# Performance work log

Measured on AMD Instinct MI355X. Metric: run time of the kernel, lower is better.

The kernel has to match this reference:

```python
"""Hybrid bidirectional encoder trunk: 4 pre-norm residual layers over a 2-D token grid.

Even layers: one combined input projection partitioned into two parallel head groups,
  A = differential attention (partial rotary, theta 500000) and
  B = grouped-query attention with per-head RMS-normalised q/k and 2-D axial rotary.
  Both sweep all keys in 128-query blocks; outputs are concatenated into one output projection.
Odd layers: C = 2-D neighbourhood attention (min(8,ROWS) x 16 clamped window, K/V gathered
  per grid-row block, learned per-head 2-D relative bias), one in/out projection.
Every layer: gated ConvFFN (centred depthwise conv, width 3, between up-projection and SiLU),
then a per-layer input embedding p[i] projected to D_MODEL and gated by sigmoid(residual).
Final RMSNorm.

Inputs: x (BATCH, SEQ, D_MODEL), p (DEPTH, BATCH, SEQ, 256), plus parameters.
Output: (BATCH, SEQ, D_MODEL).
"""
import math
import jax, jax.numpy as jnp
from jax import lax

D_MODEL = 1024
BATCH = 4
SEQ = 8192
DEPTH = 4

HEAD_DIM = 64
A_HEADS = 4
B_Q_HEADS = 8
B_KV_HEADS = 2
C_HEADS = 16
ROT_DIM = HEAD_DIM // 4
ROPE_THETA = 500000.0
AXIAL_THETA = 10000.0
GRID_W = 64
NA_KH = 8
NA_KW = 16
Q_BLOCK = 128
D_FF = 2816
CONV_W = 3
PLE_DIM = 256
EPS = 1e-6

N_EVEN = (DEPTH + 1) // 2
N_ODD = DEPTH // 2
A_QK = A_HEADS * 2 * HEAD_DIM
A_V = A_HEADS * 2 * HEAD_DIM
B_Q = B_Q_HEADS * HEAD_DIM
B_KV = B_KV_HEADS * HEAD_DIM
EVEN_IN = 2 * A_QK + A_V + B_Q + 2 * B_KV
EVEN_SPLITS = [A_QK, 2 * A_QK, 2 * A_QK + A_V, 2 * A_QK + A_V + B_Q, 2 * A_QK + A_V + B_Q + B_KV]
EVEN_MIX = A_V + B_Q
C_IN = 3 * C_HEADS * HEAD_DIM
C_MIX = C_HEADS * HEAD_DIM


def rms_norm(x, g):
    xf = x.astype(jnp.float32)
    y = xf * lax.rsqrt(jnp.mean(xf * xf, axis=-1, keepdims=True) + EPS)
    return (y * g.astype(jnp.float32)).astype(x.dtype)


def rotary(x, pos, theta):
    d = x.shape[-1]
    half = d // 2
    inv = theta ** (-jnp.arange(half, dtype=jnp.float32) / half)
    ang = pos.astype(jnp.float32)[:, None] * inv[None, :]
    shp = (1, x.shape[1]) + (1,) * (x.ndim - 3) + (half,)
    cos = jnp.cos(ang).reshape(shp)
    sin = jnp.sin(ang).reshape(shp)
    xf = x.astype(jnp.float32)
    x1, x2 = xf[..., :half], xf[..., half:]
    return jnp.concatenate([x1 * cos - x2 * sin, x2 * cos + x1 * sin], axis=-1).astype(x.dtype)


def partial_rope(x, pos):
    return jnp.concatenate([rotary(x[..., :ROT_DIM], pos, ROPE_THETA), x[..., ROT_DIM:]], axis=-1)


def axial_rope(x, row, col):
    half = x.shape[-1] // 2
    return jnp.concatenate([rotary(x[..., :half], row, AXIAL_THETA),
                            rotary(x[..., half:], col, AXIAL_THETA)], axis=-1)


def to_blocks(t):
    b, s = t.shape[:2]
    return jnp.moveaxis(t.reshape((b, s // Q_BLOCK, Q_BLOCK) + t.shape[2:]), 1, 0)


def from_blocks(t):
    t = jnp.moveaxis(t, 0, 1)
    return t.reshape((t.shape[0], t.shape[1] * t.shape[2]) + t.shape[3:])


def diff_attention(q, k, v, lam):
    scale = HEAD_DIM ** -0.5

    def block(qb):
        s = jnp.einsum('bqhjd,bkhjd->bhjqk', qb, k).astype(jnp.float32) * scale
        pr = jax.nn.softmax(s, axis=-1)
        w = (pr[:, :, 0] - lam * pr[:, :, 1]).astype(v.dtype)
        return jnp.einsum('bhqk,bkhe->bqhe', w, v)

    return from_blocks(lax.map(block, to_blocks(q)))


def gqa_attention(q, k, v):
    scale = HEAD_DIM ** -0.5

    def block(qb):
        s = jnp.einsum('bqgrd,bkgd->bgrqk', qb, k).astype(jnp.float32) * scale
        pr = jax.nn.softmax(s, axis=-1).astype(v.dtype)
        return jnp.einsum('bgrqk,bkgd->bqgrd', pr, v)

    return from_blocks(lax.map(block, to_blocks(q)))


def neighbourhood_attention(q, k, v, bias_table):
    b, s, h, d = q.shape
    rows = s // GRID_W
    kh = min(NA_KH, rows)
    kw = NA_KW
    scale = d ** -0.5
    qg = q.reshape(b, rows, GRID_W, h, d)
    kg = k.reshape(b, rows, GRID_W, h, d)
    vg = v.reshape(b, rows, GRID_W, h, d)
    r_idx = jnp.arange(rows, dtype=jnp.int32)
    row_start = jnp.clip(r_idx - kh // 2, 0, rows - kh)
    cols = jnp.arange(GRID_W, dtype=jnp.int32)
    col_start = jnp.clip(cols - kw // 2, 0, GRID_W - kw)
    col_valid = (cols[None, :] >= col_start[:, None]) & (cols[None, :] < col_start[:, None] + kw)
    dc_idx = jnp.clip(cols[None, :] - cols[:, None] + NA_KW - 1, 0, 2 * NA_KW - 2)

    def row_block(args):
        r, rs, qr = args
        kr = lax.dynamic_slice_in_dim(kg, rs, kh, axis=1)
        vr = lax.dynamic_slice_in_dim(vg, rs, kh, axis=1)
        sc = jnp.einsum('bqhd,bjkhd->bhqjk', qr, kr).astype(jnp.float32) * scale
        dr_idx = rs + jnp.arange(kh, dtype=jnp.int32) - r + NA_KH - 1
        bias = bias_table[:, dr_idx[None, :, None], dc_idx[:, None, :]]
        sc = sc + bias.astype(jnp.float32)[None]
        sc = jnp.where(col_valid[:, None, :], sc, -jnp.inf)
        pr = jax.nn.softmax(sc, axis=(-2, -1)).astype(vr.dtype)
        return jnp.einsum('bhqjk,bjkhd->bqhd', pr, vr)

    out = lax.map(row_block, (r_idx, row_start, jnp.moveaxis(qg, 1, 0)))
    return jnp.moveaxis(out, 0, 1).reshape(b, s, h * d)


def even_mixer(h, w_in, lq1, lk1, lq2, lk2, subln, q_norm, k_norm, w_out, lam_init, pos, row, col):
    b, s, _ = h.shape
    a_q, a_k, a_v, b_q, b_k, b_v = jnp.split(h @ w_in, EVEN_SPLITS, axis=-1)
    a_q = partial_rope(a_q.reshape(b, s, 2 * A_HEADS, HEAD_DIM), pos).reshape(b, s, A_HEADS, 2, HEAD_DIM)
    a_k = partial_rope(a_k.reshape(b, s, 2 * A_HEADS, HEAD_DIM), pos).reshape(b, s, A_HEADS, 2, HEAD_DIM)
    a_v = a_v.reshape(b, s, A_HEADS, 2 * HEAD_DIM)
    f32 = jnp.float32
    lam = (jnp.exp(jnp.sum(lq1.astype(f32) * lk1.astype(f32)))
           - jnp.exp(jnp.sum(lq2.astype(f32) * lk2.astype(f32))) + lam_init)
    a_o = rms_norm(diff_attention(a_q, a_k, a_v, lam), subln) * (1.0 - lam_init)
    b_q = axial_rope(rms_norm(b_q.reshape(b, s, B_Q_HEADS, HEAD_DIM), q_norm), row, col)
    b_k = axial_rope(rms_norm(b_k.reshape(b, s, B_KV_HEADS, HEAD_DIM), k_norm), row, col)
    b_q = b_q.reshape(b, s, B_KV_HEADS, B_Q_HEADS // B_KV_HEADS, HEAD_DIM)
    b_v = b_v.reshape(b, s, B_KV_HEADS, HEAD_DIM)
    b_o = gqa_attention(b_q, b_k, b_v)
    mix = jnp.concatenate([a_o.reshape(b, s, A_V), b_o.reshape(b, s, B_Q)], axis=-1)
    return mix @ w_out


def odd_mixer(h, w_in, rel_bias, w_out):
    b, s, _ = h.shape
    q, k, v = jnp.split((h @ w_in).reshape(b, s, 3, C_HEADS, HEAD_DIM), 3, axis=2)
    o = neighbourhood_attention(q[:, :, 0], k[:, :, 0], v[:, :, 0], rel_bias)
    return o @ w_out


def conv_ffn(h, w_up, conv_w, conv_b, w_down):
    u = h @ w_up
    up = jnp.pad(u, ((0, 0), (1, 1), (0, 0)))
    u = up[:, :-2] * conv_w[0] + up[:, 1:-1] * conv_w[1] + up[:, 2:] * conv_w[2] + conv_b
    gate, val = jnp.split(u, 2, axis=-1)
    return (jax.nn.silu(gate) * val) @ w_down


def setup_inputs(seed: int = 0) -> dict:
    key = jax.random.key(seed)
    ks = jax.random.split(key, 26)
    nrm = lambda k, shape, scale: jax.random.normal(k, shape, jnp.float32) * scale
    gain = lambda k, shape: 1.0 + 0.02 * jax.random.normal(k, shape, jnp.float32)
    return {
        "x": nrm(ks[0], (BATCH, SEQ, D_MODEL), 1.0),
        "p": nrm(ks[1], (DEPTH, BATCH, SEQ, PLE_DIM), 1.0),
        "attn_norm": gain(ks[2], (DEPTH, D_MODEL)),
        "w_in_ab": nrm(ks[3], (N_EVEN, D_MODEL, EVEN_IN), D_MODEL ** -0.5),
        "lambda_q1": nrm(ks[4], (N_EVEN, HEAD_DIM), 0.1),
        "lambda_k1": nrm(ks[5], (N_EVEN, HEAD_DIM), 0.1),
        "lambda_q2": nrm(ks[6], (N_EVEN, HEAD_DIM), 0.1),
        "lambda_k2": nrm(ks[7], (N_EVEN, HEAD_DIM), 0.1),
        "a_subln": gain(ks[8], (N_EVEN, 2 * HEAD_DIM)),
        "b_q_norm": gain(ks[9], (N_EVEN, HEAD_DIM)),
        "b_k_norm": gain(ks[10], (N_EVEN, HEAD_DIM)),
        "w_out_ab": nrm(ks[11], (N_EVEN, EVEN_MIX, D_MODEL), EVEN_MIX ** -0.5),
        "w_in_c": nrm(ks[12], (N_ODD, D_MODEL, C_IN), D_MODEL ** -0.5),
        "c_rel_bias": nrm(ks[13], (N_ODD, C_HEADS, 2 * NA_KH - 1, 2 * NA_KW - 1), 0.02),
        "w_out_c": nrm(ks[14], (N_ODD, C_MIX, D_MODEL), C_MIX ** -0.5),
        "ffn_norm": gain(ks[15], (DEPTH, D_MODEL)),
        "w_ffn_up": nrm(ks[16], (DEPTH, D_MODEL, 2 * D_FF), D_MODEL ** -0.5),
        "ffn_conv_w": nrm(ks[17], (DEPTH, CONV_W, 2 * D_FF), CONV_W ** -0.5),
        "ffn_conv_b": nrm(ks[18], (DEPTH, 2 * D_FF), 0.02),
        "w_ffn_down": nrm(ks[19], (DEPTH, D_FF, D_MODEL), D_FF ** -0.5),
        "ple_norm": gain(ks[20], (DEPTH, D_MODEL)),
        "w_ple_gate": nrm(ks[21], (DEPTH, D_MODEL, D_MODEL), D_MODEL ** -0.5),
        "w_ple_proj": nrm(ks[22], (DEPTH, PLE_DIM, D_MODEL), PLE_DIM ** -0.5),
        "final_norm": gain(ks[23], (D_MODEL,)),
    }


def reference(x, p, attn_norm, w_in_ab, lambda_q1, lambda_k1, lambda_q2, lambda_k2, a_subln,
              b_q_norm, b_k_norm, w_out_ab, w_in_c, c_rel_bias, w_out_c, ffn_norm, w_ffn_up,
              ffn_conv_w, ffn_conv_b, w_ffn_down, ple_norm, w_ple_gate, w_ple_proj, final_norm):
    s = x.shape[1]
    pos = jnp.arange(s, dtype=jnp.int32)
    row = pos // GRID_W
    col = pos % GRID_W
    for i in range(DEPTH):
        j = i // 2
        h = rms_norm(x, attn_norm[i])
        if i % 2 == 0:
            lam_init = 0.8 - 0.6 * math.exp(-0.3 * i)
            y = even_mixer(h, w_in_ab[j], lambda_q1[j], lambda_k1[j], lambda_q2[j], lambda_k2[j],
                           a_subln[j], b_q_norm[j], b_k_norm[j], w_out_ab[j], lam_init, pos, row, col)
        else:
            y = odd_mixer(h, w_in_c[j], c_rel_bias[j], w_out_c[j])
        x = x + y
        x = x + conv_ffn(rms_norm(x, ffn_norm[i]), w_ffn_up[i], ffn_conv_w[i], ffn_conv_b[i], w_ffn_down[i])
        gate = jax.nn.sigmoid(rms_norm(x, ple_norm[i]) @ w_ple_gate[i])
        x = x + gate * (p[i] @ w_ple_proj[i])
    return rms_norm(x, final_norm)
```

## Files before the change

kernel.hip:

```cpp
#include <hip/hip_runtime.h>
#include <hip/hip_cooperative_groups.h>
#include <cstdio>
#include <cmath>
#include <cstdint>
namespace cg = cooperative_groups;

typedef unsigned short bf16_t;
typedef short bf16x8 __attribute__((ext_vector_type(8)));
typedef float f32x16 __attribute__((ext_vector_type(16)));
typedef float f32x4 __attribute__((ext_vector_type(4)));
typedef float f32x2 __attribute__((ext_vector_type(2)));
typedef unsigned u32x4 __attribute__((ext_vector_type(4)));
typedef unsigned u32x2 __attribute__((ext_vector_type(2)));
typedef __bf16 bf16v2 __attribute__((ext_vector_type(2)));

#define DI __device__ __forceinline__

constexpr int T_TOK = 32768, SEQ = 8192, DM = 1024, DFF = 2816, PLE = 256;
constexpr float EPS = 1e-6f;
constexpr float QSCALE = 0.125f * 1.4426950408889634f;
constexpr float LOG2E = 1.4426950408889634f;
constexpr int NTHREADS = 512;
constexpr int LROW = 144;
constexpr int GT_BYTES = 256 * LROW;
// ... 91 lines not shown
    for (int i = blockIdx.x * NTHREADS + tidx(); i < 8192 + 128; i += gridDim.x * NTHREADS) {
        float sn, cs;
        if (i < 8192) {
#pragma unroll
            for (int k = 0; k < 8; ++k) { const float ang = (float)i * P.inv_a[k]; sincos_acc(ang, sn, cs); ra[i * 8 + k] = (f32x2){cs, sn}; }
        } else {
            const int q = i - 8192;
#pragma unroll
            for (int k = 0; k < 16; ++k) { const float ang = (float)q * P.inv_b[k]; sincos_acc(ang, sn, cs); rb[q * 16 + k] = (f32x2){cs, sn}; }
        }
    }
}

DI void phase_x0(const float* __restrict__ src, bf16_t* __restrict__ dst, float* __restrict__ ssq) {
    const int lane = tidx() & 63, wv = blockIdx.x * 8 + (tidx() >> 6), nw = gridDim.x * 8;
    for (int row = wv; row < T_TOK; row += nw) {
        const float* sp = src + (size_t)row * DM; f32x4 v[4]; float ss = 0.f;
#pragma unroll
        for (int i = 0; i < 4; ++i) { v[i] = *(const f32x4*)(sp + (i * 64 + lane) * 4); ss += v[i][0] * v[i][0] + v[i][1] * v[i][1] + v[i][2] * v[i][2] + v[i][3] * v[i][3]; }
#pragma unroll
        for (int o = 32; o >= 1; o >>= 1) ss += __shfl_xor(ss, o);
#pragma unroll
        for (int i = 0; i < 4; ++i) { u32x2 w; w.x = pk2(v[i][0], v[i][1]); w.y = pk2(v[i][2], v[i][3]); *(u32x2*)(dst + (size_t)row * DM + (i * 64 + lane) * 4) = w; }
        if (lane < 16) ssq[(size_t)lane * T_TOK + row] = lane == 0 ? ss : 0.f;
    }
}
DI float rstd_of(float ssq) { return __builtin_amdgcn_rsqf(ssq * (1.0f / DM) + EPS); }
DI float* wave_rstd_table(const float* __restrict__ ssqp, int tok0w, const char* xtra, int lane) {
    float* tbl = (float*)(xtra + 4096) + (tidx() >> 6) * 128;
    {
        const float* p = ssqp + tok0w + 2 * lane;
        f32x2 a[16];
#pragma unroll
        for (int i = 0; i < 16; ++i) a[i] = *(const f32x2*)(p + (size_t)i * T_TOK);
        const f32x2 t = (((a[0] + a[1]) + (a[2] + a[3])) + ((a[4] + a[5]) + (a[6] + a[7]))) + (((a[8] + a[9]) + (a[10] + a[11])) + ((a[12] + a[13]) + (a[14] + a[15])));
        *(f32x2*)(tbl + 2 * lane) = (f32x2){rstd_of(t.x), rstd_of(t.y)};
    }
    return tbl;
}

DI void phase_norm(const float* __restrict__ src, const float* __restrict__ g, bf16_t* __restrict__ dst) {
    const int lane = tidx() & 63, wv = blockIdx.x * 8 + (tidx() >> 6), nw = gridDim.x * 8;
    f32x4 gv[4];
#pragma unroll
    for (int i = 0; i < 4; ++i) gv[i] = *(const f32x4*)(g + (i * 64 + lane) * 4);
    for (int row = wv; row < T_TOK; row += nw) {
        const float* s = src + (size_t)row * DM; f32x4 v[4]; float ss = 0.f;
#pragma unroll
        for (int i = 0; i < 4; ++i) { v[i] = *(const f32x4*)(s + (i * 64 + lane) * 4); ss += v[i][0] * v[i][0] + v[i][1] * v[i][1] + v[i][2] * v[i][2] + v[i][3] * v[i][3]; }
#pragma unroll
        for (int o = 32; o >= 1; o >>= 1) ss += __shfl_xor(ss, o);
        const float rs = __builtin_amdgcn_rsqf(ss * (1.0f / DM) + EPS);
#pragma unroll
        for (int i = 0; i < 4; ++i) { u32x2 w; w.x = pk2(v[i][0] * rs * gv[i][0], v[i][1] * rs * gv[i][1]); w.y = pk2(v[i][2] * rs * gv[i][2], v[i][3] * rs * gv[i][3]); *(u32x2*)(dst + (size_t)row * DM + (i * 64 + lane) * 4) = w; }
    }
}
DI void phase_final_norm(float* __restrict__ x, const float* __restrict__ g) {
    const int lane = tidx() & 63, wv = blockIdx.x * 8 + (tidx() >> 6), nw = gridDim.x * 8;
    f32x4 gv[4];
#pragma unroll
    for (int i = 0; i < 4; ++i) gv[i] = *(const f32x4*)(g + (i * 64 + lane) * 4);
    for (int row = wv; row < T_TOK; row += nw) {
        float* s = x + (size_t)row * DM; f32x4 v[4]; float ss = 0.f;
#pragma unroll
        for (int i = 0; i < 4; ++i) { v[i] = *(const f32x4*)(s + (i * 64 + lane) * 4); ss += v[i][0] * v[i][0] + v[i][1] * v[i][1] + v[i][2] * v[i][2] + v[i][3] * v[i][3]; }
#pragma unroll
        for (int o = 32; o >= 1; o >>= 1) ss += __shfl_xor(ss, o);
        const float rs = __builtin_amdgcn_rsqf(ss * (1.0f / DM) + EPS);
#pragma unroll
        for (int i = 0; i < 4; ++i) *(f32x4*)(s + (i * 64 + lane) * 4) = v[i] * rs * gv[i];
    }
}
DI void phase_cvt_p(const float* __restrict__ src, bf16_t* __restrict__ dst) {
    const size_t n4 = (size_t)T_TOK * PLE / 4;
    for (size_t i = (size_t)blockIdx.x * NTHREADS + tidx(); i < n4; i += (size_t)gridDim.x * NTHREADS) {
        const f32x4 v = *(const f32x4*)(src + i * 4); u32x2 w; w.x = pk2(v[0], v[1]); w.y = pk2(v[2], v[3]); *(u32x2*)(dst + i * 4) = w;
    }
}

template <class Epi, bool SWP>
DI void gemm_tile(char* lds, const bf16_t* __restrict__ A, int lda, const bf16_t* __restrict__ Bt, int K, int tok0, int col0, const Epi& epi) {
    const int tid = tidx(), lane = tid & 63, wid = __builtin_amdgcn_readfirstlane(tid >> 6), wm = wid & 1, wn = wid >> 1, r = lane & 31, h = lane >> 5;
    const int lrow = tid >> 3, lkc = tid & 7;
    const char* abase = (const char*)(A + (size_t)tok0 * lda); const char* bbase = (const char*)(Bt + (size_t)col0 * K);
    const unsigned voa = (unsigned)(lrow * lda + lkc * 8) * 2u, vob = (unsigned)(lrow * K + lkc * 8) * 2u;
    const int lw = lrow * LROW + lkc * 16;
    int lwa[4];
#pragma unroll
    for (int i = 0; i < 4; ++i) {
        if (Epi::PERM_TOK) { const int gr = lrow + 64 * i, tau = gr & 127; lwa[i] = ((gr & 128) + (tau & 3) * 32 + (tau >> 2)) * LROW + lkc * 16; }
        else lwa[i] = lw + 64 * i * LROW;
    }
    u32x4 ra[4], rb[4];
#pragma unroll
    for (int i = 0; i < 4; ++i) { ra[i] = *(const u32x4*)(abase + (size_t)(64 * i) * lda * 2 + voa); rb[i] = *(const u32x4*)(bbase + (size_t)(64 * i) * K * 2 + vob); }
    epi.tile_prologue(lds, col0, tid);
    f32x16 acc[2][4];
#pragma unroll
    for (int a = 0; a < 2; ++a)
#pragma unroll
        for (int b = 0; b < 4; ++b)
#pragma unroll
            for (int i = 0; i < 16; ++i) acc[a][b][i] = 0.f;
#pragma unroll
    for (int i = 0; i < 4; ++i) { *(u32x4*)(lds + lwa[i]) = ra[i]; *(u32x4*)(lds + GT_BYTES + lw + 64 * i * LROW) = rb[i]; }
    __syncthreads();
    const int nk = K / 64;
    if (nk > 1) {
#pragma unroll
        for (int i = 0; i < 4; ++i) { ra[i] = *(const u32x4*)(abase + ((size_t)(64 * i) * lda + 64) * 2 + voa); rb[i] = *(const u32x4*)(bbase + ((size_t)(64 * i) * K + 64) * 2 + vob); }
    }
#define GBAR() do { asm volatile("s_waitcnt lgkmcnt(0)" ::: "memory"); __builtin_amdgcn_s_barrier(); asm volatile("" ::: "memory"); __builtin_amdgcn_sched_barrier(0); } while (0)
    const int grp = wid >> 2;
    if (grp == 1) GBAR();
#pragma unroll 1
    for (int kt = 0; kt < nk; ++kt) {
        const bool more = kt + 1 < nk, more2 = kt + 2 < nk;
        const char* sa = lds + (kt & 1) * 2 * GT_BYTES + (wm * 128 + r) * LROW + h * 16;
        const char* sb = lds + (kt & 1) * 2 * GT_BYTES + GT_BYTES + (wn * 64 + r) * LROW + h * 16;
        bf16x8 wf[2][2], xf[2][4];
#pragma unroll 1
        for (int hs = 0; hs < 2; ++hs) {
#pragma unroll
            for (int q = 0; q < 2; ++q) {
#pragma unroll
                for (int fb = 0; fb < 2; ++fb) wf[q][fb] = *(const bf16x8*)(sb + fb * 32 * LROW + (2 * hs + q) * 32);
#pragma unroll
                for (int tb = 0; tb < 4; ++tb) xf[q][tb] = *(const bf16x8*)(sa + tb * 32 * LROW + (2 * hs + q) * 32);
            }
            if (hs == 1 && more) {
                char* d = lds + ((kt + 1) & 1) * 2 * GT_BYTES;
                int tl = tidx();
                const int lrow2 = tl >> 3, lkc2 = tl & 7;
#pragma unroll
                for (int i = 0; i < 4; ++i) {
                    int oa;
                    if (Epi::PERM_TOK) { const int gr = lrow2 + 64 * i, tau = gr & 127; oa = ((gr & 128) + (tau & 3) * 32 + (tau >> 2)) * LROW + lkc2 * 16; }
                    else oa = (lrow2 + 64 * i) * LROW + lkc2 * 16;
                    *(u32x4*)(d + oa) = ra[i]; *(u32x4*)(d + GT_BYTES + (lrow2 + 64 * i) * LROW + lkc2 * 16) = rb[i];
                }
                if (more2) {
                    const unsigned voa2 = (unsigned)(lrow2 * lda + lkc2 * 8) * 2u, vob2 = (unsigned)(lrow2 * K + lkc2 * 8) * 2u;
#pragma unroll
                    for (int i = 0; i < 4; ++i) { ra[i] = *(const u32x4*)(abase + ((size_t)(64 * i) * lda + (kt + 2) * 64) * 2 + voa2); rb[i] = *(const u32x4*)(bbase + ((size_t)(64 * i) * K + (kt + 2) * 64) * 2 + vob2); }
                }
            }
            GBAR();
            __builtin_amdgcn_s_setprio(1);
#pragma unroll
            for (int q = 0; q < 2; ++q)
#pragma unroll
                for (int fb = 0; fb < 2; ++fb)
#pragma unroll
                    for (int tb = 0; tb < 4; ++tb) acc[fb][tb] = SWP ? mfma32(wf[q][fb], xf[q][tb], acc[fb][tb]) : mfma32(xf[q][tb], wf[q][fb], acc[fb][tb]);
            __builtin_amdgcn_s_setprio(0);
            GBAR();
        }
    }
    if (grp == 0) GBAR();
#undef GBAR
    char* sreg = lds + wid * SREG_BYTES;
    if (SWP) epi.swp(acc, tok0 + wm * 128, col0 + wn * 64, r, h, sreg, lds + 4 * GT_BYTES); else epi.nsw(acc, tok0 + wm * 128, col0 + wn * 64, r, h, sreg, lds + 4 * GT_BYTES);
    if (Epi::STAGED) __syncthreads();
}

template <class Epi>
DI void gemm_phase(char* lds, const bf16_t* A, int lda, const bf16_t* Bt, int K, int N, const Epi& epi, int vbid) {
    const int nN = N / 256;
    const int wn = __builtin_amdgcn_readfirstlane(tidx() >> 7);
    const int G = gridDim.x, bid = vbid;
    if ((G & 7) == 0) {
        const int x = bid & 7, per = G >> 3, nq = 16 * nN;
        for (int q = bid >> 3; q < nq; q += per) {
            const int tok0 = (16 * x + (q & 7) + 8 * (q / (8 * nN))) * 256, col0 = ((q >> 3) % nN) * 256;
            if (!Epi::HAS_NSW || epi.swapped(col0 + wn * 64)) gemm_tile<Epi, true>(lds, A, lda, Bt, K, tok0, col0, epi);
            else gemm_tile<Epi, false>(lds, A, lda, Bt, K, tok0, col0, epi);
        }
    } else {
        const int nU = (T_TOK / 256) * nN;
        for (int u = bid; u < nU; u += G) {
            const int tok0 = (u / nN) * 256, col0 = (u % nN) * 256;
            if (!Epi::HAS_NSW || epi.swapped(col0 + wn * 64)) gemm_tile<Epi, true>(lds, A, lda, Bt, K, tok0, col0, epi);
            else gemm_tile<Epi, false>(lds, A, lda, Bt, K, tok0, col0, epi);
        }
    }
}

DI void st_bf4(bf16_t* p, float a, float b, float c, float d) { u32x2 w; w.x = pk2(a, b); w.y = pk2(c, d); *(u32x2*)p = w; }
DI void lds_put4(char* p, float a, float b, float c, float d) { u32x2 w; w.x = pk2(a, b); w.y = pk2(c, d); *(u32x2*)p = w; }
template <int NROWS, int ROWB, bool SKIP_EDGES>
DI void stage_flush(const char* sreg, int lane, bf16_t* gbase, size_t gstride) {
    constexpr int CPR = ROWB / 16, TOTAL = NROWS * CPR;
    static_assert(NROWS * (ROWB + 16) <= SREG_BYTES, "staging region");
#pragma unroll
    for (int i = 0; i < TOTAL / 64; ++i) {
        const int idx = lane + 64 * i, row = idx / CPR, ch = idx % CPR;
        const u32x4 v = *(const u32x4*)(sreg + row * (ROWB + 16) + ch * 16);
        if (!SKIP_EDGES || (row != 0 && row != NROWS - 1)) *(u32x4*)(gbase + (size_t)row * gstride + ch * 8) = v;
    }
}

struct EpiInEven {
    bf16_t* qkb; bf16_t* avt; bf16_t* bvt; const f32x2* ropea; const f32x2* ropeb; const float* qn; const float* kn; const float* ssq;
    static constexpr bool HAS_NSW = true, PERM_TOK = false, STAGED = true;
    DI void tile_prologue(char*, int, int) const {}
    DI bool swapped(int f0) const { return !((f0 >= 1024 && f0 < 1536) || f0 >= 2176); }
    DI void nsw(f32x16 (&acc)[2][4], int tok0w, int f0w, int r, int h, char* sreg, const char* xtra) const {
        {
            const float* tbl = wave_rstd_table(ssq, tok0w, xtra, 32 * h + r);
#pragma unroll
            for (int tb = 0; tb < 4; ++tb)
#pragma unroll
                for (int g = 0; g < 4; ++g) { const f32x4 q = *(const f32x4*)(tbl + 32 * tb + 8 * g + 4 * h);
#pragma unroll
                    for (int e = 0; e < 4; ++e) { acc[0][tb][4 * g + e] *= q[e]; acc[1][tb][4 * g + e] *= q[e]; } }
        }
        {
            bf16_t* base; int drow0;
            if (f0w < 1536) { const int c = f0w - 1024; base = avt; drow0 = ((tok0w >> 13) * 4 + (c >> 7)) * 128 + (c & 127); }
            else { const int c = f0w - 2176; base = bvt; drow0 = ((tok0w >> 13) * 2 + (c >> 6)) * 64; }
            const int s0 = tok0w & (SEQ - 1);
#pragma unroll
            for (int fb = 0; fb < 2; ++fb)
#pragma unroll
                for (int tb = 0; tb < 4; ++tb)
#pragma unroll
                    for (int g = 0; g < 4; ++g)
                        lds_put4(sreg + (32 * fb + r) * 272 + (32 * tb + 8 * g + 4 * h) * 2, acc[fb][tb][4 * g], acc[fb][tb][4 * g + 1], acc[fb][tb][4 * g + 2], acc[fb][tb][4 * g + 3]);
            stage_flush<64, 256, false>(sreg, 32 * h + r, base + (size_t)drow0 * SEQ + s0, SEQ);
        }
    }
    DI void swp(f32x16 (&acc)[2][4], int tok0w, int f0w, int r, int h, char* sreg, const char* xtra) const {
        {
            const float* tbl = wave_rstd_table(ssq, tok0w, xtra, 32 * h + r);
#pragma unroll
            for (int tb = 0; tb < 4; ++tb) { const float rs = tbl[32 * tb + r];
#pragma unroll
                for (int fb = 0; fb < 2; ++fb)
#pragma unroll
                    for (int i = 0; i < 16; ++i) acc[fb][tb][i] *= rs; }
        }
        if (f0w < 1024) {
            const float sc = f0w < 512 ? QSCALE : 1.0f;
// ... 331 lines not shown
    }
    float ps0 = 0.f, ps1 = 0.f;
#pragma unroll
    for (int ks = 0; ks < 2; ++ks)
#pragma unroll
        for (int i = 0; i < 16; i += 2) { const float p0 = fexp2(s[ks][i]), p1 = fexp2(s[ks][i + 1]); ps0 += p0; ps1 += p1; s[ks][i] = p0; s[ks][i + 1] = p1; }
    l += ps0 + ps1;
#pragma unroll
    for (int ks = 0; ks < 2; ++ks)
#pragma unroll
        for (int sp = 0; sp < 2; ++sp) {
            u32x4 pw; pw.x = pk2(s[ks][8 * sp], s[ks][8 * sp + 1]); pw.y = pk2(s[ks][8 * sp + 2], s[ks][8 * sp + 3]); pw.z = pk2(s[ks][8 * sp + 4], s[ks][8 * sp + 5]); pw.w = pk2(s[ks][8 * sp + 6], s[ks][8 * sp + 7]);
            const bf16x8 pf = __builtin_bit_cast(bf16x8, pw);
            const char* vp = ldsV + r * LROW + (ks * 32 + sp * 16 + h * 8) * 2;
#pragma unroll
            for (int db = 0; db < NDB; ++db) o[db] = mfma32(*(const bf16x8*)(vp + db * 32 * LROW), pf, o[db]);
        }
}

constexpr int KT_BYTES = 64 * LROW;

DI void attn_gqa_unit(char* lds, const bf16_t* __restrict__ qkb, const bf16_t* __restrict__ bvt, bf16_t* __restrict__ mix, int u) {
    const int tid = tidx(), lane = tid & 63, wid = __builtin_amdgcn_readfirstlane(tid >> 6), r = lane & 31, h = lane >> 5;
    const int pair = u & 7, qb = u >> 3, b = pair >> 1, g = pair & 1;
    const int tq = b * SEQ + qb * 64 + (wid >> 2) * 32 + r;
    const int qhead = g * 4 + (wid & 3);
    bf16x8 qf[4];
#pragma unroll
    for (int t = 0; t < 4; ++t) qf[t] = *(const bf16x8*)(qkb + (size_t)tq * QLD + 1024 + qhead * 64 + 16 * t + 8 * h);
    f32x16 o[2];
#pragma unroll
    for (int db = 0; db < 2; ++db)
#pragma unroll
        for (int i = 0; i < 16; ++i) o[db][i] = 0.f;
    float m = 0.f, l = 0.f;
    f32x16 sinit;
#pragma unroll
    for (int i = 0; i < 16; ++i) sinit[i] = 0.f;
    const int lrow = tid >> 3, lkc = tid & 7, lw = lrow * LROW + lkc * 16;
    const bf16_t* gk = qkb + (size_t)(b * SEQ + lrow) * QLD + 1536 + g * 64 + lkc * 8;
    const bf16_t* gv = bvt + (size_t)((b * 2 + g) * 64 + lrow) * SEQ + lkc * 8;
    u32x4 rk = *(const u32x4*)gk, rv = *(const u32x4*)gv;
    *(u32x4*)(lds + lw) = rk; *(u32x4*)(lds + KT_BYTES + lw) = rv;
#pragma unroll
    for (int t = 0; t < 4; ++t) asm volatile("" : "+v"(qf[t]));
    __syncthreads();
    constexpr int NT = SEQ / 64;
#pragma unroll 1
    for (int it = 0; it < NT; ++it) {
        const bool more = it + 1 < NT;
        if (more) { rk = *(const u32x4*)(gk + (size_t)(it + 1) * 64 * QLD); rv = *(const u32x4*)(gv + (it + 1) * 64); }
        const char* buf = lds + (it & 1) * 2 * KT_BYTES;
        attn_tile<2, false>(buf, buf + KT_BYTES, qf, o, m, l, r, h, nullptr, 0, sinit, it == 0);
        if (more) { char* d = lds + ((it + 1) & 1) * 2 * KT_BYTES + lw; *(u32x4*)d = rk; *(u32x4*)(d + KT_BYTES) = rv; }
        __syncthreads();
    }
    l += __shfl_xor(l, 32);
    const float inv = 1.0f / l;
#pragma unroll
    for (int db = 0; db < 2; ++db)
#pragma unroll
        for (int g4 = 0; g4 < 4; ++g4)
            st_bf4(mix + (size_t)tq * DM + 512 + qhead * 64 + 32 * db + 8 * g4 + 4 * h, o[db][4 * g4] * inv, o[db][4 * g4 + 1] * inv, o[db][4 * g4 + 2] * inv, o[db][4 * g4 + 3] * inv);
}


DI void attn_gqa2_unit(char* lds, const bf16_t* __restrict__ qkb, const bf16_t* __restrict__ bvt, bf16_t* __restrict__ mix, int u) {
    const int tid = tidx(), lane = tid & 63, wid = __builtin_amdgcn_readfirstlane(tid >> 6), r = lane & 31, h = lane >> 5;
    const int pair = u & 7, qb = u >> 3, b = pair >> 1, g = pair & 1;
    const int tq0 = b * SEQ + qb * 128 + (wid >> 2) * 64 + r;
    const int qhead = g * 4 + (wid & 3);
    bf16x8 qf[2][4];
#pragma unroll
    for (int sb = 0; sb < 2; ++sb)
#pragma unroll
        for (int t = 0; t < 4; ++t) qf[sb][t] = *(const bf16x8*)(qkb + (size_t)(tq0 + 32 * sb) * QLD + 1024 + qhead * 64 + 16 * t + 8 * h);
    f32x16 o[2][2];
#pragma unroll
    for (int sb = 0; sb < 2; ++sb)
#pragma unroll
        for (int db = 0; db < 2; ++db)
#pragma unroll
            for (int i = 0; i < 16; ++i) o[sb][db][i] = 0.f;
    float m[2] = {-1e30f, -1e30f}, l[2] = {0.f, 0.f};
    const int lrow = tid >> 3, lkc = tid & 7, lw = lrow * LROW + lkc * 16;
    const bf16_t* gk = qkb + (size_t)(b * SEQ + lrow) * QLD + 1536 + g * 64 + lkc * 8;
    const bf16_t* gv = bvt + (size_t)((b * 2 + g) * 64 + lrow) * SEQ + lkc * 8;
    u32x4 rk = *(const u32x4*)gk, rv = *(const u32x4*)gv;
    *(u32x4*)(lds + lw) = rk; *(u32x4*)(lds + KT_BYTES + lw) = rv;
#pragma unroll
    for (int sb = 0; sb < 2; ++sb)
#pragma unroll
        for (int t = 0; t < 4; ++t) asm volatile("" : "+v"(qf[sb][t]));
    __syncthreads();
    const int pr = (r & 0x13) | ((r & 4) << 1) | ((r & 8) >> 1);
    constexpr int NT = SEQ / 64;
#pragma unroll 1
    for (int it = 0; it < NT; ++it) {
        const bool more = it + 1 < NT;
        if (more) { rk = *(const u32x4*)(gk + (size_t)(it + 1) * 64 * QLD); rv = *(const u32x4*)(gv + (it + 1) * 64); }
        const char* ldsK = lds + (it & 1) * 2 * KT_BYTES; const char* ldsV = ldsK + KT_BYTES;
        f32x16 s[2][2];
#pragma unroll
        for (int ks = 0; ks < 2; ++ks) {
            const char* kp = ldsK + (ks * 32 + pr) * LROW + h * 16;
#pragma unroll
            for (int sb = 0; sb < 2; ++sb)
#pragma unroll
                for (int i = 0; i < 16; ++i) s[sb][ks][i] = 0.f;
#pragma unroll
            for (int t = 0; t < 4; ++t) { const bf16x8 kf = *(const bf16x8*)(kp + t * 32); s[0][ks] = mfma32(kf, qf[0][t], s[0][ks]); s[1][ks] = mfma32(kf, qf[1][t], s[1][ks]); }
        }
        u32x4 pw[2][2][2];
#pragma unroll
        for (int sb = 0; sb < 2; ++sb) {
            float mx = fmaxf(s[sb][0][0], s[sb][0][1]);
#pragma unroll
            for (int i = 2; i < 16; i += 2) mx = fmaxf(mx, fmaxf(s[sb][0][i], s[sb][0][i + 1]));
#pragma unroll
            for (int i = 0; i < 16; i += 2) mx = fmaxf(mx, fmaxf(s[sb][1][i], s[sb][1][i + 1]));
            mx = xhalf_max(mx);
            if (__builtin_amdgcn_ballot_w64(mx > m[sb] + 8.0f) != 0ull) {
                const float mn = fmaxf(m[sb], mx), alpha = fexp2(m[sb] - mn);
                m[sb] = mn; l[sb] *= alpha;
#pragma unroll
                for (int db = 0; db < 2; ++db)
#pragma unroll
                    for (int i = 0; i < 16; ++i) o[sb][db][i] *= alpha;
            }
            float ps0 = 0.f, ps1 = 0.f;
#pragma unroll
            for (int ks = 0; ks < 2; ++ks)
#pragma unroll
                for (int i = 0; i < 16; i += 2) { const float p0 = fexp2(s[sb][ks][i] - m[sb]), p1 = fexp2(s[sb][ks][i + 1] - m[sb]); ps0 += p0; ps1 += p1; s[sb][ks][i] = p0; s[sb][ks][i + 1] = p1; }
            l[sb] += ps0 + ps1;
#pragma unroll
            for (int ks = 0; ks < 2; ++ks)
#pragma unroll
                for (int sp = 0; sp < 2; ++sp) {
                    pw[sb][ks][sp].x = pk2(s[sb][ks][8 * sp], s[sb][ks][8 * sp + 1]); pw[sb][ks][sp].y = pk2(s[sb][ks][8 * sp + 2], s[sb][ks][8 * sp + 3]);
                    pw[sb][ks][sp].z = pk2(s[sb][ks][8 * sp + 4], s[sb][ks][8 * sp + 5]); pw[sb][ks][sp].w = pk2(s[sb][ks][8 * sp + 6], s[sb][ks][8 * sp + 7]);
                }
        }
#pragma unroll
        for (int ks = 0; ks < 2; ++ks)
#pragma unroll
            for (int sp = 0; sp < 2; ++sp) {
                const char* vp = ldsV + r * LROW + (ks * 32 + sp * 16 + h * 8) * 2;
#pragma unroll
                for (int db = 0; db < 2; ++db) {
                    const bf16x8 vf = *(const bf16x8*)(vp + db * 32 * LROW);
                    o[0][db] = mfma32(vf, __builtin_bit_cast(bf16x8, pw[0][ks][sp]), o[0][db]);
                    o[1][db] = mfma32(vf, __builtin_bit_cast(bf16x8, pw[1][ks][sp]), o[1][db]);
                }
            }
        if (more) { char* d = lds + ((it + 1) & 1) * 2 * KT_BYTES + lw; *(u32x4*)d = rk; *(u32x4*)(d + KT_BYTES) = rv; }
        __syncthreads();
    }
#pragma unroll
    for (int sb = 0; sb < 2; ++sb) {
        const float lt = l[sb] + __shfl_xor(l[sb], 32);
        const float inv = 1.0f / lt;
#pragma unroll
        for (int db = 0; db < 2; ++db)
#pragma unroll
            for (int g4 = 0; g4 < 4; ++g4)
                st_bf4(mix + (size_t)(tq0 + 32 * sb) * DM + 512 + qhead * 64 + 32 * db + 8 * g4 + 4 * h, o[sb][db][4 * g4] * inv, o[sb][db][4 * g4 + 1] * inv, o[sb][db][4 * g4 + 2] * inv, o[sb][db][4 * g4 + 3] * inv);
    }
}

DI void attn_diff_unit(char* lds, const bf16_t* __restrict__ qkb, const bf16_t* __restrict__ avt, bf16_t* __restrict__ mix, int u, float lam, float lam_init, const float* __restrict__ subln) {
    const int tid = tidx(), lane = tid & 63, wid = __builtin_amdgcn_readfirstlane(tid >> 6), r = lane & 31, h = lane >> 5;
    const int pair = (u & 7) + 8 * (u >> 9), qb = ((u >> 3) & 31) + 32 * ((u >> 8) & 1), b = pair >> 2, hd = pair & 3;
    const int j = wid >> 2, qs = wid & 3;
    const int tq = b * SEQ + qb * 128 + qs * 32 + r;
    bf16x8 qf[4];
#pragma unroll
    for (int t = 0; t < 4; ++t) qf[t] = *(const bf16x8*)(qkb + (size_t)tq * QLD + (2 * hd + j) * 64 + 16 * t + 8 * h);
    f32x16 o[4];
#pragma unroll
    for (int db = 0; db < 4; ++db)
#pragma unroll
        for (int i = 0; i < 16; ++i) o[db][i] = 0.f;
    float m = 0.f, l = 0.f;
    f32x16 sinit;
#pragma unroll
    for (int i = 0; i < 16; ++i) sinit[i] = 0.f;
    const int lrow = tid >> 3, lkc = tid & 7, lw = lrow * LROW + lkc * 16;
    const bf16_t* gk = qkb + (size_t)(b * SEQ + lrow) * QLD + 512 + (2 * hd) * 64 + lkc * 8;
    const bf16_t* gv = avt + (size_t)((b * 4 + hd) * 128 + lrow) * SEQ + lkc * 8;
    constexpr int STG = 4 * KT_BYTES;
    u32x4 r0 = *(const u32x4*)gk, r1 = *(const u32x4*)(gk + 64), r2 = *(const u32x4*)gv, r3 = *(const u32x4*)(gv + (size_t)64 * SEQ);
    *(u32x4*)(lds + lw) = r0; *(u32x4*)(lds + KT_BYTES + lw) = r1; *(u32x4*)(lds + 2 * KT_BYTES + lw) = r2; *(u32x4*)(lds + 3 * KT_BYTES + lw) = r3;
#pragma unroll
    for (int t = 0; t < 4; ++t) asm volatile("" : "+v"(qf[t]));
    __syncthreads();
    constexpr int NT = SEQ / 64;
#pragma unroll 1
    for (int it = 0; it < NT; ++it) {
        const bool more = it + 1 < NT;
        if (more) { const bf16_t* k2 = gk + (size_t)(it + 1) * 64 * QLD; const bf16_t* v2 = gv + (it + 1) * 64; r0 = *(const u32x4*)k2; r1 = *(const u32x4*)(k2 + 64); r2 = *(const u32x4*)v2; r3 = *(const u32x4*)(v2 + (size_t)64 * SEQ); }
        const char* buf = lds + (it & 1) * STG;
        attn_tile<4, false>(buf + j * KT_BYTES, buf + 2 * KT_BYTES, qf, o, m, l, r, h, nullptr, 0, sinit, it == 0);
        if (more) { char* d = lds + ((it + 1) & 1) * STG + lw; *(u32x4*)d = r0; *(u32x4*)(d + KT_BYTES) = r1; *(u32x4*)(d + 2 * KT_BYTES) = r2; *(u32x4*)(d + 3 * KT_BYTES) = r3; }
        __syncthreads();
    }
    l += __shfl_xor(l, 32);
    const float inv = 1.0f / l;
    float* xch = (float*)lds;
    if (j == 1) {
#pragma unroll
        for (int db = 0; db < 4; ++db)
#pragma unroll
            for (int i = 0; i < 16; ++i) xch[((qs * 4 + db) * 16 + i) * 64 + lane] = o[db][i] * inv;
    }
    __syncthreads();
    if (j == 0) {
// ... 242 lines not shown
```

Measured before the change: 9.691 ms.

## Software-pipeline GEMM LDS fragment loads and fold softmax max into MFMA accumulator init

The GEMM k-loop drops the split-wavegroup double-barrier scheme, where each half-step had two barriers plus setprio. In its place it double-buffers LDS fragment registers across four k-substeps, keeping one __syncthreads per k-tile. In the GQA attention unit, the running max is subtracted by seeding the score MFMA accumulators with -m, which removes a subtraction per score element in the exp loop. The GEMM change gives up the ping-pong wave scheduling that may have overlapped MFMA and memory between wave groups, and it raises register pressure from holding two fragment sets.

```diff
diff --git a/kernel.hip b/kernel.hip
--- a/kernel.hip
+++ b/kernel.hip
@@ -197,8 +197,8 @@
 DI void gemm_tile(char* lds, const bf16_t* __restrict__ A, int lda, const bf16_t* __restrict__ Bt, int K, int tok0, int col0, const Epi& epi) {
     const int tid = tidx(), lane = tid & 63, wid = __builtin_amdgcn_readfirstlane(tid >> 6), wm = wid & 1, wn = wid >> 1, r = lane & 31, h = lane >> 5;
     const int lrow = tid >> 3, lkc = tid & 7;
-    const char* abase = (const char*)(A + (size_t)tok0 * lda); const char* bbase = (const char*)(Bt + (size_t)col0 * K);
-    const unsigned voa = (unsigned)(lrow * lda + lkc * 8) * 2u, vob = (unsigned)(lrow * K + lkc * 8) * 2u;
+    const bf16_t* ga = A + (size_t)(tok0 + lrow) * lda + lkc * 8;
+    const bf16_t* gb = Bt + (size_t)(col0 + lrow) * K + lkc * 8;
     const int lw = lrow * LROW + lkc * 16;
     int lwa[4];
 #pragma unroll
@@ -208,7 +208,7 @@
     }
     u32x4 ra[4], rb[4];
 #pragma unroll
-    for (int i = 0; i < 4; ++i) { ra[i] = *(const u32x4*)(abase + (size_t)(64 * i) * lda * 2 + voa); rb[i] = *(const u32x4*)(bbase + (size_t)(64 * i) * K * 2 + vob); }
+    for (int i = 0; i < 4; ++i) { ra[i] = *(const u32x4*)(ga + (size_t)(64 * i) * lda); rb[i] = *(const u32x4*)(gb + (size_t)(64 * i) * K); }
     epi.tile_prologue(lds, col0, tid);
     f32x16 acc[2][4];
 #pragma unroll
@@ -223,57 +223,44 @@
     const int nk = K / 64;
     if (nk > 1) {
 #pragma unroll
-        for (int i = 0; i < 4; ++i) { ra[i] = *(const u32x4*)(abase + ((size_t)(64 * i) * lda + 64) * 2 + voa); rb[i] = *(const u32x4*)(bbase + ((size_t)(64 * i) * K + 64) * 2 + vob); }
-    }
-#define GBAR() do { asm volatile("s_waitcnt lgkmcnt(0)" ::: "memory"); __builtin_amdgcn_s_barrier(); asm volatile("" ::: "memory"); __builtin_amdgcn_sched_barrier(0); } while (0)
-    const int grp = wid >> 2;
-    if (grp == 1) GBAR();
+        for (int i = 0; i < 4; ++i) { ra[i] = *(const u32x4*)(ga + (size_t)(64 * i) * lda + 64); rb[i] = *(const u32x4*)(gb + (size_t)(64 * i) * K + 64); }
+    }
 #pragma unroll 1
     for (int kt = 0; kt < nk; ++kt) {
         const bool more = kt + 1 < nk, more2 = kt + 2 < nk;
         const char* sa = lds + (kt & 1) * 2 * GT_BYTES + (wm * 128 + r) * LROW + h * 16;
         const char* sb = lds + (kt & 1) * 2 * GT_BYTES + GT_BYTES + (wn * 64 + r) * LROW + h * 16;
         bf16x8 wf[2][2], xf[2][4];
-#pragma unroll 1
-        for (int hs = 0; hs < 2; ++hs) {
-#pragma unroll
-            for (int q = 0; q < 2; ++q) {
-#pragma unroll
-                for (int fb = 0; fb < 2; ++fb) wf[q][fb] = *(const bf16x8*)(sb + fb * 32 * LROW + (2 * hs + q) * 32);
-#pragma unroll
-                for (int tb = 0; tb < 4; ++tb) xf[q][tb] = *(const bf16x8*)(sa + tb * 32 * LROW + (2 * hs + q) * 32);
-            }
-            if (hs == 1 && more) {
+#pragma unroll
+        for (int fb = 0; fb < 2; ++fb) wf[0][fb] = *(const bf16x8*)(sb + fb * 32 * LROW);
+#pragma unroll
+        for (int tb = 0; tb < 4; ++tb) xf[0][tb] = *(const bf16x8*)(sa + tb * 32 * LROW);
+#pragma unroll
+        for (int t = 0; t < 4; ++t) {
+            if (t < 3) {
+#pragma unroll
+                for (int fb = 0; fb < 2; ++fb) wf[(t + 1) & 1][fb] = *(const bf16x8*)(sb + fb * 32 * LROW + (t + 1) * 32);
+#pragma unroll
+                for (int tb = 0; tb < 4; ++tb) xf[(t + 1) & 1][tb] = *(const bf16x8*)(sa + tb * 32 * LROW + (t + 1) * 32);
+            }
+            if (t == 3 && more) {
                 char* d = lds + ((kt + 1) & 1) * 2 * GT_BYTES;
-                int tl = tidx();
-                const int lrow2 = tl >> 3, lkc2 = tl & 7;
-#pragma unroll
-                for (int i = 0; i < 4; ++i) {
-                    int oa;
-                    if (Epi::PERM_TOK) { const int gr = lrow2 + 64 * i, tau = gr & 127; oa = ((gr & 128) + (tau & 3) * 32 + (tau >> 2)) * LROW + lkc2 * 16; }
-                    else oa = (lrow2 + 64 * i) * LROW + lkc2 * 16;
-                    *(u32x4*)(d + oa) = ra[i]; *(u32x4*)(d + GT_BYTES + (lrow2 + 64 * i) * LROW + lkc2 * 16) = rb[i];
+#pragma unroll
+                for (int i = 0; i < 4; ++i) { *(u32x4*)(d + lwa[i]) = ra[i]; *(u32x4*)(d + GT_BYTES + lw + 64 * i * LROW) = rb[i]; }
+                if (more2) {
+#pragma unroll
+                    for (int i = 0; i < 4; ++i) { ra[i] = *(const u32x4*)(ga + (size_t)(64 * i) * lda + (kt + 2) * 64); rb[i] = *(const u32x4*)(gb + (size_t)(64 * i) * K + (kt + 2) * 64); }
                 }
-                if (more2) {
-                    const unsigned voa2 = (unsigned)(lrow2 * lda + lkc2 * 8) * 2u, vob2 = (unsigned)(lrow2 * K + lkc2 * 8) * 2u;
-#pragma unroll
-                    for (int i = 0; i < 4; ++i) { ra[i] = *(const u32x4*)(abase + ((size_t)(64 * i) * lda + (kt + 2) * 64) * 2 + voa2); rb[i] = *(const u32x4*)(bbase + ((size_t)(64 * i) * K + (kt + 2) * 64) * 2 + vob2); }
-                }
-            }
-            GBAR();
-            __builtin_amdgcn_s_setprio(1);
-#pragma unroll
-            for (int q = 0; q < 2; ++q)
-#pragma unroll
-                for (int fb = 0; fb < 2; ++fb)
-#pragma unroll
-                    for (int tb = 0; tb < 4; ++tb) acc[fb][tb] = SWP ? mfma32(wf[q][fb], xf[q][tb], acc[fb][tb]) : mfma32(xf[q][tb], wf[q][fb], acc[fb][tb]);
-            __builtin_amdgcn_s_setprio(0);
-            GBAR();
-        }
-    }
-    if (grp == 0) GBAR();
-#undef GBAR
+                __builtin_amdgcn_sched_barrier(0);
+            }
+#pragma unroll
+            for (int fb = 0; fb < 2; ++fb)
+#pragma unroll
+                for (int tb = 0; tb < 4; ++tb) acc[fb][tb] = SWP ? mfma32(wf[t & 1][fb], xf[t & 1][tb], acc[fb][tb]) : mfma32(xf[t & 1][tb], wf[t & 1][fb], acc[fb][tb]);
+            __builtin_amdgcn_sched_barrier(0);
+        }
+        __syncthreads();
+    }
     char* sreg = lds + wid * SREG_BYTES;
     if (SWP) epi.swp(acc, tok0 + wm * 128, col0 + wn * 64, r, h, sreg, lds + 4 * GT_BYTES); else epi.nsw(acc, tok0 + wm * 128, col0 + wn * 64, r, h, sreg, lds + 4 * GT_BYTES);
     if (Epi::STAGED) __syncthreads();
@@ -771,7 +758,12 @@
         for (int db = 0; db < 2; ++db)
 #pragma unroll
             for (int i = 0; i < 16; ++i) o[sb][db][i] = 0.f;
-    float m[2] = {-1e30f, -1e30f}, l[2] = {0.f, 0.f};
+    float m[2] = {0.f, 0.f}, l[2] = {0.f, 0.f};
+    f32x16 sinit[2];
+#pragma unroll
+    for (int sb = 0; sb < 2; ++sb)
+#pragma unroll
+        for (int i = 0; i < 16; ++i) sinit[sb][i] = 0.f;
     const int lrow = tid >> 3, lkc = tid & 7, lw = lrow * LROW + lkc * 16;
     const bf16_t* gk = qkb + (size_t)(b * SEQ + lrow) * QLD + 1536 + g * 64 + lkc * 8;
     const bf16_t* gv = bvt + (size_t)((b * 2 + g) * 64 + lrow) * SEQ + lkc * 8;
@@ -793,12 +785,9 @@
 #pragma unroll
         for (int ks = 0; ks < 2; ++ks) {
             const char* kp = ldsK + (ks * 32 + pr) * LROW + h * 16;
-#pragma unroll
-            for (int sb = 0; sb < 2; ++sb)
-#pragma unroll
-                for (int i = 0; i < 16; ++i) s[sb][ks][i] = 0.f;
-#pragma unroll
-            for (int t = 0; t < 4; ++t) { const bf16x8 kf = *(const bf16x8*)(kp + t * 32); s[0][ks] = mfma32(kf, qf[0][t], s[0][ks]); s[1][ks] = mfma32(kf, qf[1][t], s[1][ks]); }
+            { const bf16x8 kf = *(const bf16x8*)kp; s[0][ks] = mfma32(kf, qf[0][0], sinit[0]); s[1][ks] = mfma32(kf, qf[1][0], sinit[1]); }
+#pragma unroll
+            for (int t = 1; t < 4; ++t) { const bf16x8 kf = *(const bf16x8*)(kp + t * 32); s[0][ks] = mfma32(kf, qf[0][t], s[0][ks]); s[1][ks] = mfma32(kf, qf[1][t], s[1][ks]); }
         }
         u32x4 pw[2][2][2];
 #pragma unroll
@@ -809,9 +798,16 @@
 #pragma unroll
             for (int i = 0; i < 16; i += 2) mx = fmaxf(mx, fmaxf(s[sb][1][i], s[sb][1][i + 1]));
             mx = xhalf_max(mx);
-            if (__builtin_amdgcn_ballot_w64(mx > m[sb] + 8.0f) != 0ull) {
-                const float mn = fmaxf(m[sb], mx), alpha = fexp2(m[sb] - mn);
-                m[sb] = mn; l[sb] *= alpha;
+            if (it == 0 || __builtin_amdgcn_ballot_w64(mx > 8.0f) != 0ull) {
+                const float dlt = it == 0 ? mx : fmaxf(mx, 0.f);
+                const float alpha = it == 0 ? 1.0f : fexp2(-dlt);
+                m[sb] += dlt; l[sb] *= alpha;
+#pragma unroll
+                for (int i = 0; i < 16; ++i) sinit[sb][i] = -m[sb];
+#pragma unroll
+                for (int ks = 0; ks < 2; ++ks)
+#pragma unroll
+                    for (int i = 0; i < 16; ++i) s[sb][ks][i] -= dlt;
 #pragma unroll
                 for (int db = 0; db < 2; ++db)
 #pragma unroll
@@ -821,7 +817,7 @@
 #pragma unroll
             for (int ks = 0; ks < 2; ++ks)
 #pragma unroll
-                for (int i = 0; i < 16; i += 2) { const float p0 = fexp2(s[sb][ks][i] - m[sb]), p1 = fexp2(s[sb][ks][i + 1] - m[sb]); ps0 += p0; ps1 += p1; s[sb][ks][i] = p0; s[sb][ks][i + 1] = p1; }
+                for (int i = 0; i < 16; i += 2) { const float p0 = fexp2(s[sb][ks][i]), p1 = fexp2(s[sb][ks][i + 1]); ps0 += p0; ps1 += p1; s[sb][ks][i] = p0; s[sb][ks][i + 1] = p1; }
             l[sb] += ps0 + ps1;
 #pragma unroll
             for (int ks = 0; ks < 2; ++ks)
```

Measured after the change: 9.588 ms. No clear change (-1.1%).
